# Optimization experiments

Hardware: AMD Instinct MI355X
Metric: run time of the kernel (lower is better)

Reference implementation:

```python
import math
import jax, jax.numpy as jnp
from jax import lax
import numpy as np

D_MODEL = 1024
BATCH = 8
SEQ = 4096
DEPTH = 2
DEC_BATCH = 16
DEC_SEQ = 4096

HEAD_DIM = 64
MIX_WIDTH = D_MODEL
H_A = 4
H_B = 4
H_B_KV = 2
H_C = 4
H_D = 4
DILATED_PATTERNS = ((128, 1), (512, 4), (2048, 16))
T5_BUCKETS = 32
T5_MAX_DIST = 1024
GRID_W = 64
NA_ROWS = 8
NA_COLS = 16
D_Q_LORA = 256
D_KV_LORA = 128
D_NOPE = 64
D_ROPE = 32
D_V = 64
ROPE_THETA = 10000.0
QBLOCK = 128
D_FF = -(-8 * D_MODEL // (3 * 256)) * 256
IN_SIZES = (H_A * HEAD_DIM, H_A * HEAD_DIM, H_A * HEAD_DIM,
            H_B * HEAD_DIM, H_B_KV * HEAD_DIM, H_B_KV * HEAD_DIM,
            H_C * HEAD_DIM, H_C * HEAD_DIM, H_C * HEAD_DIM,
            D_Q_LORA, D_KV_LORA, D_ROPE)
D_IN = sum(IN_SIZES)
N_GROUPS = 4
GROUP_WIDTH = MIX_WIDTH // N_GROUPS
RMS_EPS = 1e-6
NEG_INF = -1e30


def rms_norm(x, g):
    xf = x.astype(jnp.float32)
    y = xf * lax.rsqrt(jnp.mean(xf * xf, axis=-1, keepdims=True) + RMS_EPS)
    return (y * g.astype(jnp.float32)).astype(x.dtype)


def rope_angles(pos, dim):
    inv = 1.0 / (ROPE_THETA ** (jnp.arange(0, dim, 2, dtype=jnp.float32) / dim))
    return pos.astype(jnp.float32)[:, None] * inv[None, :]


def apply_rope(x, ang):
    x1, x2 = jnp.split(x, 2, axis=-1)
    cos = jnp.cos(ang)[:, None, :].astype(x.dtype)
    sin = jnp.sin(ang)[:, None, :].astype(x.dtype)
    return jnp.concatenate([x1 * cos - x2 * sin, x1 * sin + x2 * cos], axis=-1)


def t5_bucket(rel):
    nb = T5_BUCKETS // 2
    max_exact = nb // 2
    n = jnp.abs(rel)
    n_f = jnp.maximum(n, max_exact).astype(jnp.float32)
    large = max_exact + (jnp.log(n_f / max_exact) / math.log(T5_MAX_DIST / max_exact)
                         * (nb - max_exact)).astype(jnp.int32)
    large = jnp.minimum(large, nb - 1)
    return jnp.where(rel > 0, nb, 0) + jnp.where(n < max_exact, n, large)


def dilated_window_attention(q, k, v, t5_bias):
    B, S, H, Dh = q.shape
    nblk = S // QBLOCK
    scale = Dh ** -0.5
    outs, lses = [], []
    for window, dil in DILATED_PATTERNS:
        half = window // (2 * dil)
        off = jnp.arange(-half, half + 1, dtype=jnp.int32) * dil
        bias = t5_bias[t5_bucket(off)].T.astype(jnp.float32)

        def block(i, off=off, bias=bias):
            qpos = i * QBLOCK + jnp.arange(QBLOCK, dtype=jnp.int32)
            kidx = qpos[:, None] + off[None, :]
            valid = (kidx >= 0) & (kidx < S)
            kidx = jnp.clip(kidx, 0, S - 1)
            qb = lax.dynamic_slice_in_dim(q, i * QBLOCK, QBLOCK, axis=1)
            kg = k[:, kidx]
            vg = v[:, kidx]
            s = jnp.einsum('bqhd,bqkhd->bhqk', qb, kg).astype(jnp.float32) * scale + bias[:, None, :]
            s = jnp.where(valid[None, None], s, NEG_INF)
            m = jnp.max(s, axis=-1, keepdims=True)
            e = jnp.exp(s - m)
            l = jnp.sum(e, axis=-1, keepdims=True)
            o = jnp.einsum('bhqk,bqkhd->bqhd', e.astype(v.dtype), vg).astype(jnp.float32)
            o = o / jnp.transpose(l, (0, 2, 1, 3))
            lse = (m + jnp.log(l))[..., 0]
            return o, lse

        o, lse = lax.map(block, jnp.arange(nblk))
        outs.append(jnp.moveaxis(o, 0, 1).reshape(B, S, H, Dh))
        lses.append(jnp.transpose(lse, (1, 2, 0, 3)).reshape(B, H, S))
    w = jax.nn.softmax(jnp.stack(lses, axis=0), axis=0)
    w = jnp.transpose(w, (0, 1, 3, 2))[..., None]
    return jnp.sum(w * jnp.stack(outs, axis=0), axis=0)


def dense_block_attention(q, k, v):
    B, S, G, R, Dq = q.shape
    Dv = v.shape[-1]
    scale = Dq ** -0.5

    def block(i):
        qb = lax.dynamic_slice_in_dim(q, i * QBLOCK, QBLOCK, axis=1)
        s = jnp.einsum('bqgrd,bkgd->bgrqk', qb, k).astype(jnp.float32) * scale
        p = jax.nn.softmax(s, axis=-1).astype(v.dtype)
        return jnp.einsum('bgrqk,bkgd->bqgrd', p, v)

    o = lax.map(block, jnp.arange(S // QBLOCK))
    return jnp.moveaxis(o, 0, 1).reshape(B, S, G * R, Dv)


def neighborhood_attention(q, k, v, rpb):
    B, S, H, Dh = q.shape
    rows = S // GRID_W
    kr = min(NA_ROWS, rows)
    scale = Dh ** -0.5
    qg = q.reshape(B, rows, GRID_W, H, Dh)
    kg = k.reshape(B, rows, GRID_W, H, Dh)
    vg = v.reshape(B, rows, GRID_W, H, Dh)
    cols = jnp.arange(GRID_W, dtype=jnp.int32)
    cs = jnp.clip(cols - NA_COLS // 2, 0, GRID_W - NA_COLS)
    cidx = cs[:, None] + jnp.arange(NA_COLS, dtype=jnp.int32)[None, :]
    dc = cidx - cols[:, None]

    def row_block(r):
        rs = jnp.clip(r - kr // 2, 0, rows - kr)
        k_rows = lax.dynamic_slice_in_dim(kg, rs, kr, axis=1)
        v_rows = lax.dynamic_slice_in_dim(vg, rs, kr, axis=1)
        k_n = k_rows[:, :, cidx]
        v_n = v_rows[:, :, cidx]
        q_r = lax.dynamic_index_in_dim(qg, r, axis=1, keepdims=False)
        dr = rs + jnp.arange(kr, dtype=jnp.int32) - r
        bias = rpb[:, dr[None, :, None] + NA_ROWS - 1, dc[:, None, :] + NA_COLS - 1]
        s = jnp.einsum('bchd,brckhd->bhcrk', q_r, k_n).astype(jnp.float32) * scale
        s = s + bias.astype(jnp.float32)[None]
        p = jax.nn.softmax(s.reshape(B, H, GRID_W, kr * NA_COLS), axis=-1)
        p = p.reshape(B, H, GRID_W, kr, NA_COLS).astype(v.dtype)
        return jnp.einsum('bhcrk,brckhd->bchd', p, v_n)

    o = lax.map(row_block, jnp.arange(rows))
    return jnp.moveaxis(o, 0, 1).reshape(B, S, H, Dh)


def mixing_layer(h, t5_bias, w_in, b_q_gain, b_k_gain, c_rpb, d_q_gain, d_w_uq,
                 d_kv_gain, d_w_ukv, out_gain, w_out):
    B, S, _ = h.shape
    proj = h @ w_in
    splits = [int(c) for c in np.cumsum(IN_SIZES)[:-1]]
    aq, ak, av, bq, bk, bv, cq, ck, cv, dq, dkv, dkr = jnp.split(proj, splits, axis=-1)

    def heads(t, n):
        return t.reshape(B, S, n, t.shape[-1] // n)

    t = jnp.arange(S, dtype=jnp.int32)

    o_a = dilated_window_attention(heads(aq, H_A), heads(ak, H_A), heads(av, H_A), t5_bias)

    qb = rms_norm(heads(bq, H_B), b_q_gain)
    kb = rms_norm(heads(bk, H_B_KV), b_k_gain)
    ang_r = rope_angles(t // GRID_W, HEAD_DIM // 2)
    ang_c = rope_angles(t % GRID_W, HEAD_DIM // 2)
    hd2 = HEAD_DIM // 2
    qb = jnp.concatenate([apply_rope(qb[..., :hd2], ang_r), apply_rope(qb[..., hd2:], ang_c)], axis=-1)
    kb = jnp.concatenate([apply_rope(kb[..., :hd2], ang_r), apply_rope(kb[..., hd2:], ang_c)], axis=-1)
    qb = qb.reshape(B, S, H_B_KV, H_B // H_B_KV, HEAD_DIM)
    o_b = dense_block_attention(qb, kb, heads(bv, H_B_KV))

    o_c = neighborhood_attention(heads(cq, H_C), heads(ck, H_C), heads(cv, H_C), c_rpb)

    ang_t = rope_angles(t, D_ROPE)
    q_d = (rms_norm(dq, d_q_gain) @ d_w_uq).reshape(B, S, H_D, D_NOPE + D_ROPE)
    q_d = jnp.concatenate([q_d[..., :D_NOPE], apply_rope(q_d[..., D_NOPE:], ang_t)], axis=-1)
    kv_d = (rms_norm(dkv, d_kv_gain) @ d_w_ukv).reshape(B, S, H_D, D_NOPE + D_V)
    k_rope = jnp.broadcast_to(apply_rope(dkr[:, :, None, :], ang_t), (B, S, H_D, D_ROPE))
    k_d = jnp.concatenate([kv_d[..., :D_NOPE], k_rope], axis=-1)
    o_d = dense_block_attention(q_d[:, :, :, None, :], k_d, kv_d[..., D_NOPE:])

    o = jnp.stack([o_a.astype(h.dtype).reshape(B, S, GROUP_WIDTH),
                   o_b.reshape(B, S, GROUP_WIDTH),
                   o_c.reshape(B, S, GROUP_WIDTH),
                   o_d.reshape(B, S, GROUP_WIDTH)], axis=-2)
    o = rms_norm(o, out_gain.reshape(N_GROUPS, GROUP_WIDTH))
    return o.reshape(B, S, MIX_WIDTH) @ w_out


def swiglu(h, w_gate, w_up, w_down):
    return (jax.nn.silu(h @ w_gate) * (h @ w_up)) @ w_down


def trunk(x, t5_bias, norm_mix, w_in, b_q_gain, b_k_gain, c_rpb, d_q_gain, d_w_uq,
          d_kv_gain, d_w_ukv, out_gain, w_out, norm_ffn, w_gate, w_up, w_down, final_norm):
    for l in range(DEPTH):
        h = rms_norm(x, norm_mix[l])
        x = x + mixing_layer(h, t5_bias, w_in[l], b_q_gain[l], b_k_gain[l], c_rpb[l],
                             d_q_gain[l], d_w_uq[l], d_kv_gain[l], d_w_ukv[l],
                             out_gain[l], w_out[l])
        h = rms_norm(x, norm_ffn[l])
        x = x + swiglu(h, w_gate[l], w_up[l], w_down[l])
    return rms_norm(x, final_norm)


def setup_inputs(seed: int = 0) -> dict:
    key = jax.random.key(seed)
    ks = jax.random.split(key, 20)
    f32 = jnp.float32

    def nrm(k, shape, scale):
        return jax.random.normal(k, shape, f32) * scale

    def gain(k, shape):
        return 1.0 + 0.05 * jax.random.normal(k, shape, f32)

    return {
        "x_prompt": nrm(ks[0], (BATCH, SEQ, D_MODEL), 1.0),
        "x_sample": nrm(ks[1], (DEC_BATCH, DEC_SEQ, D_MODEL), 1.0),
        "t5_bias": nrm(ks[2], (T5_BUCKETS, H_A), 0.5),
        "norm_mix": gain(ks[3], (DEPTH, D_MODEL)),
        "w_in": nrm(ks[4], (DEPTH, D_MODEL, D_IN), D_MODEL ** -0.5),
        "b_q_gain": gain(ks[5], (DEPTH, HEAD_DIM)),
        "b_k_gain": gain(ks[6], (DEPTH, HEAD_DIM)),
        "c_rpb": nrm(ks[7], (DEPTH, H_C, 2 * NA_ROWS - 1, 2 * NA_COLS - 1), 0.5),
        "d_q_gain": gain(ks[8], (DEPTH, D_Q_LORA)),
        "d_w_uq": nrm(ks[9], (DEPTH, D_Q_LORA, H_D * (D_NOPE + D_ROPE)), D_Q_LORA ** -0.5),
        "d_kv_gain": gain(ks[10], (DEPTH, D_KV_LORA)),
        "d_w_ukv": nrm(ks[11], (DEPTH, D_KV_LORA, H_D * (D_NOPE + D_V)), D_KV_LORA ** -0.5),
        "out_gain": gain(ks[12], (DEPTH, MIX_WIDTH)),
        "w_out": nrm(ks[13], (DEPTH, MIX_WIDTH, D_MODEL), MIX_WIDTH ** -0.5),
        "norm_ffn": gain(ks[14], (DEPTH, D_MODEL)),
        "w_gate": nrm(ks[15], (DEPTH, D_MODEL, D_FF), D_MODEL ** -0.5),
        "w_up": nrm(ks[16], (DEPTH, D_MODEL, D_FF), D_MODEL ** -0.5),
        "w_down": nrm(ks[17], (DEPTH, D_FF, D_MODEL), D_FF ** -0.5),
        "final_norm": gain(ks[18], (D_MODEL,)),
    }


def reference(x_prompt, x_sample, t5_bias, norm_mix, w_in, b_q_gain, b_k_gain, c_rpb,
              d_q_gain, d_w_uq, d_kv_gain, d_w_ukv, out_gain, w_out, norm_ffn,
              w_gate, w_up, w_down, final_norm):
    y_prompt = trunk(x_prompt, t5_bias, norm_mix, w_in, b_q_gain, b_k_gain, c_rpb, d_q_gain,
                     d_w_uq, d_kv_gain, d_w_ukv, out_gain, w_out, norm_ffn, w_gate, w_up,
                     w_down, final_norm)
    y_sample = trunk(x_sample, t5_bias, norm_mix, w_in, b_q_gain, b_k_gain, c_rpb, d_q_gain,
                     d_w_uq, d_kv_gain, d_w_ukv, out_gain, w_out, norm_ffn, w_gate, w_up,
                     w_down, final_norm)
    return (y_prompt, y_sample)
```

## Files before the change

### kernel.hip

```cpp
#include <hip/hip_runtime.h>
#include <hip/hip_cooperative_groups.h>
#include <cstdio>
#include <cstdint>
namespace cg = cooperative_groups;

#ifndef ONE_LAUNCH
#define ONE_LAUNCH 1
#endif

#define DI __device__ __forceinline__
typedef short bf16x8 __attribute__((ext_vector_type(8)));
typedef short s16x4 __attribute__((ext_vector_type(4)));
typedef float f32x16 __attribute__((ext_vector_type(16)));
typedef float f32x4 __attribute__((ext_vector_type(4)));
typedef float f32x2 __attribute__((ext_vector_type(2)));
typedef unsigned u32x4 __attribute__((ext_vector_type(4)));
typedef unsigned u32x2 __attribute__((ext_vector_type(2)));
typedef __bf16 bf16v2 __attribute__((ext_vector_type(2)));
typedef unsigned short u16;

constexpr int T_TOK = 98304, SEQ = 4096, DM = 1024, DIN = 2464, DINP = 2560, DFF = 2816;
constexpr int NPROMPT = 8 * 4096;
constexpr int NTHR = 512;
constexpr float LOG2E = 1.4426950408889634f;
// ... 219 lines not shown
    if (ASCALE) {
      if ((kt & 3) == 0) {
        const int g = kt >> 2;
#pragma unroll
        for (int pp = 0; pp < 4; ++pp) {
          f32x4 s4 = *(const f32x4*)(ssq + (size_t)(m0 + lrow + 64 * pp) * 16 + 4 * g);
          sc[pp] = rsqrtf((s4[0] + s4[1] + s4[2] + s4[3]) * (1.f / 256.f) + EPS);
        }
      }
#pragma unroll
      for (int pp = 0; pp < 4; ++pp)
#pragma unroll
        for (int e = 0; e < 4; ++e) ra[pp][e] = pack2(bflo(ra[pp][e]) * sc[pp], bfhi(ra[pp][e]) * sc[pp]);
    }
#pragma unroll
    for (int pp = 0; pp < 4; ++pp) *(u32x4*)(As + (buf * BM + lrow + 64 * pp) * GS + kc * 8) = ra[pp];
#pragma unroll
    for (int pp = 0; pp < 4; ++pp) *(u32x4*)(Bs + (buf * 256 + lrow + 64 * pp) * GS + kc * 8) = rb[pp];
  };
  auto compute = [&](int buf) {
    const u16* Ab = As + (buf * BM + wm * 128 + r) * GS + 8 * h;
    const u16* Bb = Bs + (buf * 256 + wn * 64 + r) * GS + 8 * h;
#pragma unroll
    for (int ks = 0; ks < 4; ++ks) {
      bf16x8 b0 = *(const bf16x8*)(Bb + ks * 16);
      bf16x8 b1 = *(const bf16x8*)(Bb + 32 * GS + ks * 16);
#pragma unroll
      for (int tm = 0; tm < TMW; ++tm) {
        bf16x8 a = *(const bf16x8*)(Ab + tm * 32 * GS + ks * 16);
        acc[tm][0] = mfma(a, b0, acc[tm][0]);
        acc[tm][1] = mfma(a, b1, acc[tm][1]);
      }
    }
  };
  gload(0);
  lstore(0, 0);
  if (KT > 1) gload(1);
  __syncthreads();
  for (int kt = 0; kt < KT; ++kt) {
    compute(kt & 1);
    if (kt + 1 < KT) lstore((kt + 1) & 1, kt + 1);
    if (kt + 2 < KT) gload(kt + 2);
    __syncthreads();
  }

  const int wms = __builtin_amdgcn_readfirstlane(wm), wns = __builtin_amdgcn_readfirstlane(wn);
  const int mrow0 = m0 + wms * 128;
  const int nwb = n0 + wns * 64;
  if (ROWNORM) {
#pragma unroll
    for (int tm = 0; tm < TMW; ++tm) {
#pragma unroll
      for (int i = 0; i < 16; ++i) {
        const float rs = rowscale[wms * 128 + 4 * h + 32 * tm + (i & 3) + 8 * (i >> 2)];
        acc[tm][0][i] *= rs; acc[tm][1][i] *= rs;
      }
    }
  }
  if (EPI == EPI_SWIGLU) {
    u16* dw = (u16*)(p.ws + OFF_ACT) + (size_t)mrow0 * DFF + (nwb >> 1);
    const unsigned lo = (unsigned)(4 * h) * DFF + r;
#pragma unroll
    for (int tm = 0; tm < TMW; ++tm) {
#pragma unroll
      for (int i = 0; i < 16; ++i) {
        const float g = acc[tm][0][i], u = acc[tm][1][i];
        const float a = g * __builtin_amdgcn_rcpf(1.f + fexp2(-g * LOG2E)) * u;
        dw[lo + (unsigned)((32 * tm + (i & 3) + 8 * (i >> 2)) * DFF)] = (u16)(pack2(a, 0.f) & 0xffff);
      }
      __builtin_amdgcn_sched_barrier(0);
    }
  } else {
#pragma unroll
    for (int tn = 0; tn < 2; ++tn) {
      const int nb0 = nwb + 32 * tn;
      if (EPI == EPI_RES) {
        const float* xw = (layer == 0 ? (m0 < NPROMPT ? p.x_prompt + (size_t)mrow0 * DM : p.x_sample + (size_t)(mrow0 - NPROMPT) * DM) : p.out + (size_t)mrow0 * DM) + nb0;
        float* ow = p.out + (size_t)mrow0 * DM + nb0;
        const unsigned lo = (unsigned)(4 * h) * DM + r;
#pragma unroll
        for (int tm = 0; tm < TMW; ++tm) {
#pragma unroll
          for (int g4 = 0; g4 < 4; ++g4) {
            float xv[4];
#pragma unroll
            for (int e = 0; e < 4; ++e) xv[e] = xw[lo + (unsigned)((32 * tm + 8 * g4 + e) * DM)];
#pragma unroll
            for (int e = 0; e < 4; ++e) ow[lo + (unsigned)((32 * tm + 8 * g4 + e) * DM)] = xv[e] + acc[tm][tn][4 * g4 + e];
          }
          __builtin_amdgcn_sched_barrier(0);
        }
      } else {
        u16* dw; int ld; bool ok = true;
        if (EPI == EPI_PROJ) { dw = (u16*)(p.ws + OFF_PROJ) + (size_t)mrow0 * DIN + nb0; ld = DIN; ok = (nb0 + r) < DIN; }
        else if (EPI == EPI_UQ) { dw = (u16*)(p.ws + OFF_QD) + (size_t)mrow0 * 384 + nb0; ld = 384; ok = nb0 < 384; }
        else {
          const int head = nb0 >> 7, w = nb0 & 127;
          if (w < 64) { dw = (u16*)(p.ws + OFF_KD) + (size_t)mrow0 * 384 + head * 96 + w; ld = 384; }
          else { dw = (u16*)(p.ws + OFF_VD) + (size_t)mrow0 * 256 + head * 64 + (w - 64); ld = 256; }
        }
        const unsigned lo = (unsigned)(4 * h) * ld + r;
        if (ok) {
#pragma unroll
          for (int tm = 0; tm < TMW; ++tm) {
#pragma unroll
            for (int i = 0; i < 16; ++i) dw[lo + (unsigned)((32 * tm + (i & 3) + 8 * (i >> 2)) * ld)] = (u16)(pack2(acc[tm][tn][i], 0.f) & 0xffff);
            __builtin_amdgcn_sched_barrier(0);
          }
        }
      }
    }
  }
  if (ROWNORM) __syncthreads();
}


typedef float f32x4v __attribute__((ext_vector_type(4)));
constexpr int G8_HT = 128 * 64;
DI int lds_byte8(int r, int c) { const int st = (r >> 4) * 2 + (c >> 5), ob = (r & 15) * 64 + (c & 31) * 2; return st * 1024 + (ob ^ (((ob >> 9) & 1) << 5)); }
DI void stage_rc8(int b, int& R, int& C) { const int st = b >> 10, sb = b & 1023, swz = sb ^ (((sb >> 9) & 1) << 5); R = (st >> 1) * 16 + (swz >> 6); C = (st & 1) * 32 + ((swz & 63) >> 1); }

DI void gemm8_prestage(const u16* __restrict__ A, const u16* __restrict__ Bt, int K, int brow, int bcol, char* smem) {
  u16* shm = (u16*)smem;
  const int tid = opaque_tid();
  int sr0, sc0, sr1, sc1;
  stage_rc8(tid * 16, sr0, sc0);
  stage_rc8(tid * 16 + 8192, sr1, sc1);
  const unsigned go0 = (unsigned)sr0 * K + sc0, go1 = (unsigned)sr1 * K + sc1;
#define G8P_STAGE(P, BASE, br) do { const u16* g_ = (BASE) + (size_t)(br) * K; \
    __builtin_amdgcn_global_load_lds((const unsigned*)(g_ + go0), (__attribute__((address_space(3))) unsigned*)((char*)(P) + tid * 16), 16, 0, 0); \
    __builtin_amdgcn_global_load_lds((const unsigned*)(g_ + go1), (__attribute__((address_space(3))) unsigned*)((char*)(P) + tid * 16 + 8192), 16, 0, 0); } while (0)
  G8P_STAGE(shm + 4 * G8_HT, Bt, bcol); G8P_STAGE(shm, A, brow);
  G8P_STAGE(shm + 5 * G8_HT, Bt, bcol + 128); G8P_STAGE(shm + G8_HT, A, brow + 128);
#undef G8P_STAGE
}

template <int EPI, bool GSCALE = false>
DI void gemm8_tile(const Params& p, int layer, const u16* __restrict__ A, const u16* __restrict__ Bt, int K, int brow, int bcol, char* smem,
                   bool next_valid, int next_brow, int next_bcol) {
  u16* shm = (u16*)smem;
  const int tid = opaque_tid();
  float* gfac = (float*)(smem + 8 * G8_HT * 2);
  if (GSCALE) {
    if (tid < 256) {
      const float* sq = (const float*)(p.ws + OFF_SSQ) + (size_t)(brow + tid) * 16;
      float rs[4];
#pragma unroll
      for (int g = 0; g < 4; ++g) { const f32x4 s4 = *(const f32x4*)(sq + 4 * g); rs[g] = rsqrtf((s4[0] + s4[1] + s4[2] + s4[3]) * (1.f / 256.f) + EPS); }
      gfac[tid] = rs[0] / rs[1]; gfac[256 + tid] = rs[1] / rs[2]; gfac[512 + tid] = rs[2] / rs[3]; gfac[768 + tid] = rs[3];
    }
  }
  const int wid = tid >> 6, lane = tid & 63, wr = wid >> 2, wc = wid & 3, fr = lane & 15, fq = lane >> 4;
  int sr0, sc0, sr1, sc1;
  stage_rc8(tid * 16, sr0, sc0);
  stage_rc8(tid * 16 + 8192, sr1, sc1);
  const unsigned go0 = (unsigned)sr0 * K + sc0, go1 = (unsigned)sr1 * K + sc1;
#define G8_SA(b, hh) (shm + ((b) * 2 + (hh)) * G8_HT)
#define G8_SB(b, hh) (shm + (4 + (b) * 2 + (hh)) * G8_HT)
#define G8_STAGE(P, BASE, br, kt) do { const u16* g_ = (BASE) + (size_t)(br) * K + (size_t)(kt) * 64; \
    __builtin_amdgcn_global_load_lds((const unsigned*)(g_ + go0), (__attribute__((address_space(3))) unsigned*)((char*)(P) + tid * 16), 16, 0, 0); \
    __builtin_amdgcn_global_load_lds((const unsigned*)(g_ + go1), (__attribute__((address_space(3))) unsigned*)((char*)(P) + tid * 16 + 8192), 16, 0, 0); } while (0)
#define G8_LDA(dst, b, hh) _Pragma("unroll") for (int m = 0; m < 4; ++m) _Pragma("unroll") for (int k = 0; k < 2; ++k) \
    dst[m][k] = *reinterpret_cast<const bf16x8*>((char*)G8_SA(b, hh) + lds_byte8(wr * 64 + m * 16 + fr, k * 32 + fq * 8))
#define G8_LDB(dst, b, hh) _Pragma("unroll") for (int n = 0; n < 2; ++n) _Pragma("unroll") for (int k = 0; k < 2; ++k) \
    dst[n][k] = *reinterpret_cast<const bf16x8*>((char*)G8_SB(b, hh) + lds_byte8(wc * 32 + n * 16 + fr, k * 32 + fq * 8))
#define G8_MMA(ai, bj, At_, Bt_) do { __builtin_amdgcn_s_setprio(1); \
    _Pragma("unroll") for (int m = 0; m < 4; ++m) _Pragma("unroll") for (int n = 0; n < 2; ++n) _Pragma("unroll") for (int k = 0; k < 2; ++k) \
      acc[ai][bj][m][n] = __builtin_amdgcn_mfma_f32_16x16x32_bf16(At_[m][k], Bt_[n][k], acc[ai][bj][m][n], 0, 0, 0); \
    __builtin_amdgcn_s_setprio(0); } while (0)
#define G8_WAIT_V(n) asm volatile("s_waitcnt vmcnt(" #n ")" ::: "memory")
#define G8_WAIT_L(n) asm volatile("s_waitcnt lgkmcnt(" #n ")" ::: "memory")
#define G8_BAR __builtin_amdgcn_s_barrier()
#define G8_SCHED __builtin_amdgcn_sched_barrier(0)
  f32x4v acc[2][2][4][2];
#pragma unroll
  for (int a = 0; a < 2; ++a)
#pragma unroll
    for (int b = 0; b < 2; ++b)
#pragma unroll
      for (int m = 0; m < 4; ++m)
#pragma unroll
        for (int n = 0; n < 2; ++n) acc[a][b][m][n] = (f32x4v){0.f, 0.f, 0.f, 0.f};
  bf16x8 At[4][2], B0[2][2], B1[2][2];
  const int nt = K / 64;
  if (wr == 1) G8_BAR;
  G8_WAIT_V(4); G8_BAR;
  G8_STAGE(G8_SB(1, 0), Bt, bcol, 1); G8_STAGE(G8_SA(1, 0), A, brow, 1); G8_STAGE(G8_SB(1, 1), Bt, bcol + 128, 1);
  G8_WAIT_V(6); G8_BAR;
  for (int t = 0; t < nt - 2; t += 2) {
    G8_LDB(B0, 0, 0); G8_SCHED; G8_LDA(At, 0, 0); G8_STAGE(G8_SA(1, 1), A, brow + 128, t + 1);
    G8_WAIT_L(8); G8_BAR; G8_WAIT_L(0); G8_MMA(0, 0, At, B0); G8_BAR; G8_SCHED;
    G8_LDB(B1, 0, 1); G8_STAGE(G8_SB(0, 0), Bt, bcol, t + 2);
    G8_BAR; G8_WAIT_L(0); G8_MMA(0, 1, At, B1); G8_BAR;
    G8_LDA(At, 0, 1); G8_STAGE(G8_SA(0, 0), A, brow, t + 2);
    G8_BAR; G8_WAIT_L(0); G8_MMA(1, 0, At, B0); G8_BAR; G8_SCHED;
    G8_STAGE(G8_SB(0, 1), Bt, bcol + 128, t + 2);
    G8_WAIT_V(6); G8_BAR; G8_MMA(1, 1, At, B1); G8_BAR;
    G8_LDB(B0, 1, 0); G8_SCHED; G8_LDA(At, 1, 0); G8_STAGE(G8_SA(0, 1), A, brow + 128, t + 2);
    G8_WAIT_L(8); G8_BAR; G8_WAIT_L(0); G8_MMA(0, 0, At, B0); G8_BAR; G8_SCHED;
    G8_LDB(B1, 1, 1); G8_STAGE(G8_SB(1, 0), Bt, bcol, t + 3);
    G8_BAR; G8_WAIT_L(0); G8_MMA(0, 1, At, B1); G8_BAR;
    G8_LDA(At, 1, 1); G8_STAGE(G8_SA(1, 0), A, brow, t + 3);
    G8_BAR; G8_WAIT_L(0); G8_MMA(1, 0, At, B0); G8_BAR; G8_SCHED;
    G8_STAGE(G8_SB(1, 1), Bt, bcol + 128, t + 3);
    G8_WAIT_V(6); G8_BAR; G8_MMA(1, 1, At, B1); G8_BAR;
    if (GSCALE && (t & 3) == 2) {
      const float* gf = gfac + (t >> 2) * 256 + wr * 64 + fq * 4;
#pragma unroll
      for (int ai = 0; ai < 2; ++ai)
#pragma unroll
        for (int m = 0; m < 4; ++m) {
          const f32x4 f4 = *(const f32x4*)(gf + ai * 128 + m * 16);
#pragma unroll
          for (int bj = 0; bj < 2; ++bj)
#pragma unroll
            for (int n = 0; n < 2; ++n)
#pragma unroll
              for (int j = 0; j < 4; ++j) acc[ai][bj][m][n][j] *= f4[j];
        }
    }
  }
  { G8_LDB(B0, 0, 0); G8_LDA(At, 0, 0); G8_STAGE(G8_SA(1, 1), A, brow + 128, nt - 1);
    G8_BAR; G8_WAIT_L(0); G8_MMA(0, 0, At, B0); G8_BAR;
    G8_LDB(B1, 0, 1); G8_BAR; G8_WAIT_L(0); G8_MMA(0, 1, At, B1); G8_BAR;
    G8_LDA(At, 0, 1); G8_WAIT_V(4); G8_BAR; G8_WAIT_L(0); G8_MMA(1, 0, At, B0); G8_MMA(1, 1, At, B1); G8_BAR; }
  { G8_LDB(B0, 1, 0); G8_LDA(At, 1, 0); G8_WAIT_V(2); G8_BAR; G8_WAIT_L(0); G8_MMA(0, 0, At, B0); G8_BAR;
    G8_LDB(B1, 1, 1); G8_WAIT_V(0); G8_BAR; G8_WAIT_L(0); G8_MMA(0, 1, At, B1); G8_BAR;
    G8_LDA(At, 1, 1); G8_BAR; G8_WAIT_L(0); G8_MMA(1, 0, At, B0); G8_MMA(1, 1, At, B1); G8_BAR; }
  if (wr == 0) G8_BAR;
  if (GSCALE) {
    const float* gf = gfac + 768 + wr * 64 + fq * 4;
#pragma unroll
    for (int ai = 0; ai < 2; ++ai)
#pragma unroll
      for (int m = 0; m < 4; ++m) {
        const f32x4 f4 = *(const f32x4*)(gf + ai * 128 + m * 16);
#pragma unroll
        for (int bj = 0; bj < 2; ++bj)
#pragma unroll
          for (int n = 0; n < 2; ++n)
#pragma unroll
            for (int j = 0; j < 4; ++j) acc[ai][bj][m][n][j] *= f4[j];
      }
  }
  if (next_valid) gemm8_prestage(A, Bt, K, next_brow, next_bcol, smem);
  const int wrs = __builtin_amdgcn_readfirstlane(wr), wcs = __builtin_amdgcn_readfirstlane(wc);
#pragma unroll
  for (int ai = 0; ai < 2; ++ai) {
    const int mrow0 = brow + ai * 128 + wrs * 64;
#pragma unroll
    for (int bj = 0; bj < 2; ++bj) {
      const int ncol0 = bcol + bj * 128 + wcs * 32;
      if (EPI == EPI_SWIGLU) {
        u16* dw = (u16*)(p.ws + OFF_ACT) + (size_t)mrow0 * DFF + (ncol0 >> 1);
        const unsigned lo = (unsigned)(fq * 4) * DFF + fr;
#pragma unroll
        for (int m = 0; m < 4; ++m) {
#pragma unroll
          for (int j = 0; j < 4; ++j) {
            const float g = acc[ai][bj][m][0][j], u = acc[ai][bj][m][1][j];
            const float a = g * __builtin_amdgcn_rcpf(1.f + fexp2(-g * LOG2E)) * u;
            dw[lo + (unsigned)((m * 16 + j) * DFF)] = (u16)(pack2(a, 0.f) & 0xffff);
          }
        }
        __builtin_amdgcn_sched_barrier(0);
      } else if (EPI == EPI_RES) {
#pragma unroll
        for (int n = 0; n < 2; ++n) {
          const float* xw = (layer == 0 ? (brow < NPROMPT ? p.x_prompt + (size_t)mrow0 * DM : p.x_sample + (size_t)(mrow0 - NPROMPT) * DM) : p.out + (size_t)mrow0 * DM) + ncol0 + n * 16;
          float* ow = p.out + (size_t)mrow0 * DM + ncol0 + n * 16;
          const unsigned lo = (unsigned)(fq * 4) * DM + fr;
#pragma unroll
          for (int m = 0; m < 4; ++m) {
            float xv[4];
#pragma unroll
            for (int j = 0; j < 4; ++j) xv[j] = xw[lo + (unsigned)((m * 16 + j) * DM)];
#pragma unroll
            for (int j = 0; j < 4; ++j) ow[lo + (unsigned)((m * 16 + j) * DM)] = xv[j] + acc[ai][bj][m][n][j];
          }
          __builtin_amdgcn_sched_barrier(0);
        }
      } else {
#pragma unroll
        for (int n = 0; n < 2; ++n) {
          const int nb0 = ncol0 + n * 16;
          if (nb0 < DIN) {
            u16* dw = (u16*)(p.ws + OFF_PROJ) + (size_t)mrow0 * DIN + nb0;
            const unsigned lo = (unsigned)(fq * 4) * DIN + fr;
#pragma unroll
            for (int m = 0; m < 4; ++m)
#pragma unroll
              for (int j = 0; j < 4; ++j) dw[lo + (unsigned)((m * 16 + j) * DIN)] = (u16)(pack2(acc[ai][bj][m][n][j], 0.f) & 0xffff);
          }
          __builtin_amdgcn_sched_barrier(0);
        }
      }
    }
  }
  G8_WAIT_V(0);
  __syncthreads();
}

DI void e1_chunk(const Params& p, int layer, int chunk) {
  const int tid = opaque_tid();
  const int l8 = tid & 7, hv = (tid >> 3) & 7;
  const size_t tok = (size_t)chunk * 8 + (tid >> 6);
  u16* proj = (u16*)(p.ws + OFF_PROJ);
  const int t = (int)(tok & 4095);
  const bool isq = hv < 4, isb = hv < 6, isd = hv == 6;
  const bool act = isb || (isd && l8 < 4);
  const u16* src = proj + tok * DIN + (isq ? 768 + 64 * hv : (isb ? 1024 + 64 * (hv - 4) : 2432)) + (act ? l8 * 8 : 0);
  float x[8];
  {
    u32x4 w = *(const u32x4*)src;
#pragma unroll
    for (int e = 0; e < 4; ++e) { x[2 * e] = bflo(w[e]); x[2 * e + 1] = bfhi(w[e]); }
  }
  float post = 1.f;
  if (isb) {
    float ss = 0.f;
#pragma unroll
    for (int e = 0; e < 8; ++e) ss += x[e] * x[e];
    ss += __shfl_xor(ss, 1); ss += __shfl_xor(ss, 2); ss += __shfl_xor(ss, 4);
    const float rstd = rsqrtf(ss * (1.f / 64.f) + EPS);
    const float* gain = (isq ? p.b_q_gain : p.b_k_gain) + layer * 64 + l8 * 8;
#pragma unroll
    for (int e = 0; e < 8; ++e) x[e] = x[e] * rstd * gain[e];
    if (isq) post = QSCALE64;
  }
  const int pos = isd ? t : ((l8 < 4) ? (t >> 6) : (t & 63));
  const f32x4* rt = (const f32x4*)(p.ws + OFF_ROPE) + (size_t)pos * 8 + (l8 & 1) * 4;
  const float sgn = (l8 & 2) ? 1.f : -1.f;
#pragma unroll
  for (int e2 = 0; e2 < 4; ++e2) {
    const f32x4 cs4 = rt[e2];
#pragma unroll
    for (int q = 0; q < 2; ++q) {
      const int e = 2 * e2 + q;
      const float other = __shfl_xor(x[e], 2);
      x[e] = (x[e] * cs4[2 * q] + sgn * other * cs4[2 * q + 1]) * post;
    }
  }
  u32x4 w;
#pragma unroll
  for (int e = 0; e < 4; ++e) w[e] = pack2(x[2 * e], x[2 * e + 1]);
  if (isb) *(u32x4*)(proj + tok * DIN + (isq ? 768 + 64 * hv : 1024 + 64 * (hv - 4)) + l8 * 8) = w;
  else if (isd && l8 < 4) {
    u16* kd = (u16*)(p.ws + OFF_KD) + tok * 384 + 64 + l8 * 8;
#pragma unroll
    for (int hh = 0; hh < 4; ++hh) *(u32x4*)(kd + hh * 96) = w;
  }
}

template <int MODE>
DI void attn_tile(const Params& p, int layer, int tile, char* smem) {
  constexpr int DQK = (MODE == 3) ? 96 : 64;
  constexpr int NKQ = DQK / 16;
  constexpr int KROW = DQK + 8;
  constexpr int VROW = 72;
  constexpr int KCH = DQK / 8;
  constexpr int KLD = (64 * KCH + NTHR - 1) / NTHR;
  u16* Ks = (u16*)smem;
  u16* Vs = (u16*)(smem + 26624);
  float* tbl = (float*)(smem + 26624 + 18432);

  const int tid = opaque_tid(), lane = tid & 63, wave = tid >> 6, r = lane & 31, h = lane >> 5;
  const int qb = tile & 15, head = (tile >> 4) & 3, seq = tile >> 6;
  const size_t tok0 = (size_t)seq * SEQ;
  const u16* proj = (const u16*)(p.ws + OFF_PROJ);
  const u16 *Qp, *Kp, *Vp;
  int ldq, ldk, ldv;
  if (MODE == 0) { Qp = proj + 64 * head; Kp = proj + 256 + 64 * head; Vp = proj + 512 + 64 * head; ldq = ldk = ldv = DIN; }
  else if (MODE == 1) { Qp = proj + 768 + 64 * head; Kp = proj + 1024 + 64 * (head >> 1); Vp = proj + 1152 + 64 * (head >> 1); ldq = ldk = ldv = DIN; }
  else if (MODE == 2) { Qp = proj + 1280 + 64 * head; Kp = proj + 1536 + 64 * head; Vp = proj + 1792 + 64 * head; ldq = ldk = ldv = DIN; }
  else { Qp = (const u16*)(p.ws + OFF_QD) + 96 * head; Kp = (const u16*)(p.ws + OFF_KD) + 96 * head; Vp = (const u16*)(p.ws + OFF_VD) + 64 * head; ldq = ldk = 384; ldv = 256; }

  int kt0 = 0, kt1 = 64;
  if (MODE == 0) { kt0 = 4 * qb - 16; if (kt0 < 0) kt0 = 0; kt1 = 4 * qb + 20; if (kt1 > 64) kt1 = 64; }
  if (MODE == 2) { int r0 = 4 * qb - 4; r0 = r0 < 0 ? 0 : (r0 > 56 ? 56 : r0); int r1 = 4 * qb + 3 - 4; r1 = r1 < 0 ? 0 : (r1 > 56 ? 56 : r1); kt0 = r0; kt1 = r1 + 8; }

  if (MODE == 0) { const float* src = (const float*)(p.ws + OFF_TBLA) + head * 2560; for (int i = tid; i < 2560; i += NTHR) tbl[i] = src[i]; }
  if (MODE == 2) { const float* src = p.c_rpb + (size_t)(layer * 4 + head) * 465; for (int i = tid; i < 465; i += NTHR) tbl[i] = src[i] * LOG2E; }

  const int qpos = qb * 256 + wave * 32 + r;
  bf16x8 qf[NKQ];
  {
    const u16* qrow = Qp + (tok0 + qpos) * ldq + 8 * h;
#pragma unroll
    for (int d0 = 0; d0 < NKQ; ++d0) qf[d0] = *(const bf16x8*)(qrow + d0 * 16);
  }
  if (MODE == 3) {
    bf16x8 x1 = qf[NKQ - 2], x2 = qf[NKQ - 1];
    const f32x4* rt = (const f32x4*)(p.ws + OFF_ROPE) + (size_t)qpos * 8 + 4 * h;
#pragma unroll
    for (int j2 = 0; j2 < 4; ++j2) {
      const f32x4 cs4 = rt[j2];
#pragma unroll
      for (int e = 0; e < 2; ++e) {
        const int j = 2 * j2 + e;
        const float c = cs4[2 * e], sn = cs4[2 * e + 1];
        float a = __uint_as_float(((unsigned)(u16)x1[j]) << 16), b = __uint_as_float(((unsigned)(u16)x2[j]) << 16);
        unsigned w = pack2(a * c - b * sn, a * sn + b * c);
        x1[j] = (short)(w & 0xffff); x2[j] = (short)(w >> 16);
      }
    }
    qf[NKQ - 2] = x1; qf[NKQ - 1] = x2;
  }

  u32x4 rk0[KLD], rv0, rk1[KLD], rv1;
  const u16* Kt = Kp + tok0 * ldk;
  const u16* Vt = Vp + tok0 * ldv;
  unsigned koff[KLD];
#pragma unroll
  for (int pp = 0; pp < KLD; ++pp) { int c = tid + NTHR * pp; if (c >= 64 * KCH) c = tid; const int row = c / KCH, col = c % KCH; koff[pp] = (unsigned)row * ldk + col * 8; }
  const unsigned voff = (unsigned)(tid >> 3) * ldv + (tid & 7) * 8;
  const int ktl = kt1 - 1;
  auto gload = [&](u32x4 (&rk)[KLD], u32x4& rv, int kt) {
    kt = kt < ktl ? kt : ktl;
#pragma unroll
    for (int pp = 0; pp < KLD; ++pp) rk[pp] = *(const u32x4*)(Kt + (koff[pp] + (unsigned)(kt * 64) * ldk));
    rv = *(const u32x4*)(Vt + (voff + (unsigned)(kt * 64) * ldv));
  };
  auto lstore = [&](u32x4 (&rk)[KLD], u32x4& rv, int buf) {
#pragma unroll
    for (int pp = 0; pp < KLD; ++pp) { const int c = tid + NTHR * pp; if (c < 64 * KCH) { const int row = c / KCH, col = c % KCH; *(u32x4*)(Ks + (buf * 64 + row) * KROW + col * 8) = rk[pp]; } }
    *(u32x4*)(Vs + (buf * 64 + (tid >> 3)) * VROW + (tid & 7) * 8) = rv;
  };

  f32x16 o0, o1, negm;
#pragma unroll
  for (int i = 0; i < 16; ++i) { o0[i] = 0.f; o1[i] = 0.f; negm[i] = 0.f; }
  float mref = 0.f, lsum = 0.f;
  bool started = false;
  int qr = 0, qc = 0, cs = 0, rs = 0;
  if (MODE == 2) { qr = qpos >> 6; qc = qpos & 63; cs = qc - 8; cs = cs < 0 ? 0 : (cs > 48 ? 48 : cs); rs = qr - 4; rs = rs < 0 ? 0 : (rs > 56 ? 56 : rs); }
  const int i16 = lane & 15, qq = i16 >> 2, pp4 = i16 & 3, g16 = (lane >> 4) & 1;

  auto compute = [&](int buf, int kt) {
    bool active = true;
    if (MODE == 2) active = (kt >= rs) && (kt < rs + 8);
    if (active) {
      const u16* Kb = Ks + buf * 64 * KROW + r * KROW + 8 * h;
      const u16* Vb = Vs + buf * 64 * VROW;
      f32x16 s0 = negm, s1 = negm;
#pragma unroll
      for (int d0 = 0; d0 < NKQ; ++d0) {
        bf16x8 k0 = *(const bf16x8*)(Kb + d0 * 16);
        bf16x8 k1 = *(const bf16x8*)(Kb + 32 * KROW + d0 * 16);
        s0 = mfma(k0, qf[d0], s0);
        s1 = mfma(k1, qf[d0], s1);
      }
      if (MODE == 0) {
        const float* tb = tbl + (kt * 64 + 4 * h - qpos + 1280);
#pragma unroll
        for (int i = 0; i < 16; ++i) { s0[i] += tb[(i & 3) + 8 * (i >> 2)]; s1[i] += tb[32 + (i & 3) + 8 * (i >> 2)]; }
      }
      if (MODE == 2) {
        const float* tb = tbl + (kt - qr + 7) * 31 + (15 - qc);
#pragma unroll
        for (int i = 0; i < 16; ++i) {
          const int kc0 = 4 * h + (i & 3) + 8 * (i >> 2), kc1 = kc0 + 32;
          const bool v0 = (kc0 >= cs) && (kc0 < cs + 16), v1 = (kc1 >= cs) && (kc1 < cs + 16);
          const float b0 = tb[v0 ? kc0 : qc], b1 = tb[v1 ? kc1 : qc];
          s0[i] = v0 ? s0[i] + b0 : NEGBIG;
          s1[i] = v1 ? s1[i] + b1 : NEGBIG;
        }
      }
      float ma = __builtin_fmaxf(__builtin_fmaxf(s0[0], s0[1]), s0[2]), mb = __builtin_fmaxf(__builtin_fmaxf(s1[0], s1[1]), s1[2]);
#pragma unroll
      for (int i = 3; i < 15; i += 2) { ma = __builtin_fmaxf(__builtin_fmaxf(ma, s0[i]), s0[i + 1]); mb = __builtin_fmaxf(__builtin_fmaxf(mb, s1[i]), s1[i + 1]); }
      float mt = __builtin_fmaxf(__builtin_fmaxf(ma, s0[15]), s1[15]);
      mt = hmax(__builtin_fmaxf(mt, mb));
      const bool fresh = !started && (mt > -1e29f);
      if (__any(fresh || (started && mt > 8.f))) {
        float delta = 0.f, al = 1.f;
        if (fresh) { delta = mt; started = true; }
        else if (started) { delta = __builtin_fmaxf(mt, 0.f); al = fexp2(-delta); }
        mref += delta;
        lsum *= al;
#pragma unroll
        for (int i = 0; i < 16; ++i) { o0[i] *= al; o1[i] *= al; s0[i] -= delta; s1[i] -= delta; negm[i] = -mref; }
      }
      float ps = 0.f;
#pragma unroll
      for (int i = 0; i < 16; ++i) { s0[i] = fexp2(s0[i]); s1[i] = fexp2(s1[i]); ps += s0[i] + s1[i]; }
      lsum += ps;
#pragma unroll
      for (int c = 0; c < 2; ++c) {
#pragma unroll
        for (int s = 0; s < 2; ++s) {
          u32x4 pw;
          if (c == 0) pw = (u32x4){pack2(s0[8 * s], s0[8 * s + 1]), pack2(s0[8 * s + 2], s0[8 * s + 3]), pack2(s0[8 * s + 4], s0[8 * s + 5]), pack2(s0[8 * s + 6], s0[8 * s + 7])};
          else pw = (u32x4){pack2(s1[8 * s], s1[8 * s + 1]), pack2(s1[8 * s + 2], s1[8 * s + 3]), pack2(s1[8 * s + 4], s1[8 * s + 5]), pack2(s1[8 * s + 6], s1[8 * s + 7])};
          const bf16x8 pf = __builtin_bit_cast(bf16x8, pw);
          const u16* vp = Vb + (32 * c + 16 * s + 4 * h + qq) * VROW + 16 * g16 + 4 * pp4;
          {
            s16x4 lo = tr_read(vp), hi = tr_read(vp + 8 * VROW);
            bf16x8 vf = __builtin_shufflevector(lo, hi, 0, 1, 2, 3, 4, 5, 6, 7);
            o0 = mfma(vf, pf, o0);
          }
          {
            s16x4 lo = tr_read(vp + 32), hi = tr_read(vp + 8 * VROW + 32);
            bf16x8 vf = __builtin_shufflevector(lo, hi, 0, 1, 2, 3, 4, 5, 6, 7);
            o1 = mfma(vf, pf, o1);
          }
        }
      }
    }
  };

  const int ntile = kt1 - kt0;
  gload(rk0, rv0, kt0);
  lstore(rk0, rv0, 0);
  gload(rk0, rv0, kt0 + 1);
  gload(rk1, rv1, kt0 + 2);
  __syncthreads();
  for (int j = 0; j < ntile; j += 2) {
    compute(0, kt0 + j);
    lstore(rk0, rv0, 1);
    gload(rk0, rv0, kt0 + j + 3);
    __syncthreads();
    if (j + 1 >= ntile) break;
    compute(1, kt0 + j + 1);
    lstore(rk1, rv1, 0);
    gload(rk1, rv1, kt0 + j + 4);
    __syncthreads();
  }
  lsum = hsum(lsum);
  const float inv = 1.f / lsum;
  float sq = 0.f;
#pragma unroll
  for (int i = 0; i < 16; ++i) { o0[i] *= inv; o1[i] *= inv; sq += o0[i] * o0[i] + o1[i] * o1[i]; }
  sq = hsum(sq);
  if (h == 0) ((float*)(p.ws + OFF_SSQ))[(tok0 + qpos) * 16 + MODE * 4 + head] = sq;
  u16* op = (u16*)(p.ws + OFF_ACTB) + (tok0 + qpos) * DM + MODE * 256 + head * 64 + 4 * h;
#pragma unroll
  for (int g4 = 0; g4 < 4; ++g4) {
    u32x2 w0 = {pack2(o0[4 * g4], o0[4 * g4 + 1]), pack2(o0[4 * g4 + 2], o0[4 * g4 + 3])};
    u32x2 w1 = {pack2(o1[4 * g4], o1[4 * g4 + 1]), pack2(o1[4 * g4 + 2], o1[4 * g4 + 3])};
    *(u32x2*)(op + 8 * g4) = w0;
    *(u32x2*)(op + 32 + 8 * g4) = w1;
  }
}


DI bool sb_tile(int bid, int nb, int it, int NT, int& mt, int& nt) {
  const int G = nb >> 3, x = bid & 7, l = bid >> 3;
  const int s = l + it * G;
  const int sb = (s >> 5) * 8 + x, w = s & 31;
  const int NG = NT >> 1;
  if (sb >= 24 * NG) return false;
  const int mg = sb / NG, ng = sb - mg * NG;
  mt = mg * 16 + (w >> 1); nt = ng * 2 + (w & 1);
  return true;
}

DI bool att_tile_index(int bid, int nb, int it, int& tile) {
  if (nb != 256) { tile = bid + it * nb; return tile < 1536; }
  const int x = bid & 7, l = bid >> 3;
  const int pair = 2 * (it * 8 + x) + (l >> 4);
  tile = pair * 16 + ((l + 3 * it) & 15);
  return pair < 96;
}

template <int EPI, bool GSCALE = false>
DI void gemm8_phase(const Params& p, int layer, const u16* A, const u16* Bt, int K, int NT, char* smem) {
  const int bid = blockIdx.x, nb = gridDim.x;
  int mt, nt;
  bool have = sb_tile(bid, nb, 0, NT, mt, nt);
  if (have) gemm8_prestage(A, Bt, K, mt * 256, nt * 256, smem);
  for (int it = 0; have; ++it) {
    int mt2 = 0, nt2 = 0;
    const bool have2 = sb_tile(bid, nb, it + 1, NT, mt2, nt2);
    gemm8_tile<EPI, GSCALE>(p, layer, A, Bt, K, mt * 256, nt * 256, smem, have2, mt2 * 256, nt2 * 256);
    have = have2; mt = mt2; nt = nt2;
  }
}

constexpr int NPHASE = 17;
constexpr int MT = T_TOK / 256;

DI void run_phase(const Params& p, int ph, char* smem) {
  const int bid = blockIdx.x, nb = gridDim.x;
  u16* wtb = (u16*)(p.ws + OFF_WT);
  const u16* actb = (const u16*)(p.ws + OFF_ACTB);
  if (ph == 0) {
    for (int j = bid; j < 128; j += nb) rope_tab_build(p.ws, j * NTHR + opaque_tid());
    for (int j = bid; j < WJ_TOTAL; j += nb) wprep_job(p, j, smem);
    for (int rb = bid; rb < T_TOK / 8; rb += nb) norm_rows(p, 0, rb, 0);
    return;
  }
  if (ph == 16) { for (int rb = bid; rb < T_TOK / 8; rb += nb) norm_rows(p, 1, rb, 1); return; }
  const int layer = (ph - 1) >> 3, sub = (ph - 1) & 7;
  const u16* wl = wtb + (size_t)layer * WT_LAYER;
  switch (sub) {
    case 0:
      gemm8_phase<EPI_PROJ>(p, layer, actb, wl + WT_IN, 1024, 10, smem);
      break;
    case 1:
      for (int c = bid; c < T_TOK / 8; c += nb) e1_chunk(p, layer, c);
      for (int t = bid; t < MT * 2; t += nb) { const int nt = t & 1, mt = t >> 1; gemm_tile<EPI_UQ, false, true>(p, layer, (const u16*)(p.ws + OFF_PROJ) + 2048, DIN, wl + WT_UQ, 256, mt * 256, nt * 256, smem); }
      for (int t = bid; t < MT * 2; t += nb) { const int nt = t & 1, mt = t >> 1; gemm_tile<EPI_UKV, false, true>(p, layer, (const u16*)(p.ws + OFF_PROJ) + 2304, DIN, wl + WT_UKV, 128, mt * 256, nt * 256, smem); }
      break;
    case 2:
      for (int it = 0, t; att_tile_index(bid, nb, it, t); ++it) attn_tile<3>(p, layer, t, smem);
      for (int it = 0, t; att_tile_index(bid, nb, it, t); ++it) attn_tile<1>(p, layer, t, smem);
      for (int it = 0, t; att_tile_index(bid, nb, it, t); ++it) attn_tile<0>(p, layer, t, smem);
      for (int it = 0, t; att_tile_index(bid, nb, it, t); ++it) attn_tile<2>(p, layer, t, smem);
      break;
    case 3:
      gemm8_phase<EPI_RES, true>(p, layer, actb, wl + WT_OUT, 1024, 4, smem);
      break;
    case 4:
      for (int rb = bid; rb < T_TOK / 8; rb += nb) norm_rows(p, 1, rb, 0);
      break;
    case 5:
      gemm8_phase<EPI_SWIGLU>(p, layer, actb, wl + WT_GU, 1024, 22, smem);
      break;
    case 6:
      gemm8_phase<EPI_RES>(p, 1, (const u16*)(p.ws + OFF_ACT), wl + WT_DN, DFF, 4, smem);
      break;
    case 7:
      for (int rb = bid; rb < T_TOK / 8; rb += nb) norm_rows(p, 1, rb, 0);
      break;
  }
}

__global__ void __launch_bounds__(NTHR, 2) mega(Params p, int ph_lo, int ph_hi) {
  __shared__ __attribute__((aligned(16))) char smem[SMEM_BYTES];
  cg::grid_group grid = cg::this_grid();
  for (int ph = ph_lo; ph < ph_hi; ++ph) {
    if (ph > ph_lo) grid.sync();
    run_phase(p, ph, smem);
#ifdef DUPMASK
    if (ph >= 1 && ph < 16 && ((DUPMASK >> ((ph - 1) & 7)) & 1)) { grid.sync(); run_phase(p, ph, smem); }
#endif
  }
}

extern "C" void kernel_launch(void* const* d_in, const int* in_sizes, int n_in, void* d_out, int out_size, void* d_ws, size_t ws_size, hipStream_t stream) {
  Params p{};
  p.x_prompt = (const float*)d_in[0]; p.x_sample = (const float*)d_in[1]; p.t5_bias = (const float*)d_in[2]; p.norm_mix = (const float*)d_in[3];
  p.w_in = (const float*)d_in[4]; p.b_q_gain = (const float*)d_in[5]; p.b_k_gain = (const float*)d_in[6]; p.c_rpb = (const float*)d_in[7];
  p.d_q_gain = (const float*)d_in[8]; p.d_w_uq = (const float*)d_in[9]; p.d_kv_gain = (const float*)d_in[10]; p.d_w_ukv = (const float*)d_in[11];
  p.out_gain = (const float*)d_in[12]; p.w_out = (const float*)d_in[13]; p.norm_ffn = (const float*)d_in[14]; p.w_gate = (const float*)d_in[15];
  p.w_up = (const float*)d_in[16]; p.w_down = (const float*)d_in[17]; p.final_norm = (const float*)d_in[18];
  p.out = (float*)d_out; p.ws = (char*)d_ws;
  if (ws_size < WS_NEED) { fprintf(stderr, "workspace too small: %zu < %zu\n", ws_size, (size_t)WS_NEED); return; }
  static int grid_blocks = 0;
  if (!grid_blocks) {
    int dev = 0, cus = 0, per_cu = 0;
    hipGetDevice(&dev);
    hipDeviceGetAttribute(&cus, hipDeviceAttributeMultiprocessorCount, dev);
    hipOccupancyMaxActiveBlocksPerMultiprocessor(&per_cu, mega, NTHR, 0);
    if (per_cu < 1) per_cu = 1;
    if (per_cu > 1) per_cu = 1;
    grid_blocks = cus * per_cu;
  }
#if ONE_LAUNCH
  int lo = 0, hi = NPHASE;
  void* args[] = {&p, &lo, &hi};
  hipError_t e = hipLaunchCooperativeKernel((void*)mega, dim3(grid_blocks), dim3(NTHR), args, 0, stream);
  if (e != hipSuccess) fprintf(stderr, "cooperative launch failed: %s (grid %d)\n", hipGetErrorString(e), grid_blocks);
#else
  for (int ph = 0; ph < NPHASE; ++ph) hipLaunchKernelGGL(mega, dim3(grid_blocks), dim3(NTHR), 0, stream, p, ph, ph + 1);
#endif
}
```

Before: 9.925 ms.

## Restructure QK-norm/rope to one thread per head row and hoist V reads

The e1 QK-norm plus rotary pass now gives each thread a whole 64-wide head row, or the 32-wide MLA rope slice, instead of splitting a row over 8 lanes. This removes the cross-lane shuffles for the RMS reduction and the rope partner exchange. The cost is more registers per thread and strided per-thread global accesses. In the attention inner loop, all eight transposed V fragments are now read from LDS before the QK MFMAs, so LDS latency can overlap compute, at the price of extra VGPRs.

```diff
diff --git a/kernel.hip b/kernel.hip
--- a/kernel.hip
+++ b/kernel.hip
@@ -545,53 +545,64 @@
 }
 
 DI void e1_chunk(const Params& p, int layer, int chunk) {
-  const int tid = opaque_tid();
-  const int l8 = tid & 7, hv = (tid >> 3) & 7;
-  const size_t tok = (size_t)chunk * 8 + (tid >> 6);
+  const int j = chunk & 7;
+  const size_t tok = (size_t)(chunk >> 3) * NTHR + opaque_tid();
+  if (j == 7) return;
   u16* proj = (u16*)(p.ws + OFF_PROJ);
   const int t = (int)(tok & 4095);
-  const bool isq = hv < 4, isb = hv < 6, isd = hv == 6;
-  const bool act = isb || (isd && l8 < 4);
-  const u16* src = proj + tok * DIN + (isq ? 768 + 64 * hv : (isb ? 1024 + 64 * (hv - 4) : 2432)) + (act ? l8 * 8 : 0);
-  float x[8];
-  {
-    u32x4 w = *(const u32x4*)src;
-#pragma unroll
-    for (int e = 0; e < 4; ++e) { x[2 * e] = bflo(w[e]); x[2 * e + 1] = bfhi(w[e]); }
-  }
-  float post = 1.f;
-  if (isb) {
+  if (j < 6) {
+    u16* ptr = proj + tok * DIN + (j < 4 ? 768 + 64 * j : 1024 + 64 * (j - 4));
+    const float* gain = (j < 4 ? p.b_q_gain : p.b_k_gain) + layer * 64;
+    const float post = j < 4 ? QSCALE64 : 1.f;
+    float x[64];
     float ss = 0.f;
 #pragma unroll
-    for (int e = 0; e < 8; ++e) ss += x[e] * x[e];
-    ss += __shfl_xor(ss, 1); ss += __shfl_xor(ss, 2); ss += __shfl_xor(ss, 4);
+    for (int c = 0; c < 8; ++c) {
+      u32x4 w = *(const u32x4*)(ptr + c * 8);
+#pragma unroll
+      for (int e = 0; e < 4; ++e) { x[c * 8 + 2 * e] = bflo(w[e]); x[c * 8 + 2 * e + 1] = bfhi(w[e]); }
+    }
+#pragma unroll
+    for (int d = 0; d < 64; ++d) ss += x[d] * x[d];
     const float rstd = rsqrtf(ss * (1.f / 64.f) + EPS);
-    const float* gain = (isq ? p.b_q_gain : p.b_k_gain) + layer * 64 + l8 * 8;
-#pragma unroll
-    for (int e = 0; e < 8; ++e) x[e] = x[e] * rstd * gain[e];
-    if (isq) post = QSCALE64;
-  }
-  const int pos = isd ? t : ((l8 < 4) ? (t >> 6) : (t & 63));
-  const f32x4* rt = (const f32x4*)(p.ws + OFF_ROPE) + (size_t)pos * 8 + (l8 & 1) * 4;
-  const float sgn = (l8 & 2) ? 1.f : -1.f;
-#pragma unroll
-  for (int e2 = 0; e2 < 4; ++e2) {
-    const f32x4 cs4 = rt[e2];
-#pragma unroll
-    for (int q = 0; q < 2; ++q) {
-      const int e = 2 * e2 + q;
-      const float other = __shfl_xor(x[e], 2);
-      x[e] = (x[e] * cs4[2 * q] + sgn * other * cs4[2 * q + 1]) * post;
-    }
-  }
-  u32x4 w;
-#pragma unroll
-  for (int e = 0; e < 4; ++e) w[e] = pack2(x[2 * e], x[2 * e + 1]);
-  if (isb) *(u32x4*)(proj + tok * DIN + (isq ? 768 + 64 * hv : 1024 + 64 * (hv - 4)) + l8 * 8) = w;
-  else if (isd && l8 < 4) {
-    u16* kd = (u16*)(p.ws + OFF_KD) + tok * 384 + 64 + l8 * 8;
-#pragma unroll
-    for (int hh = 0; hh < 4; ++hh) *(u32x4*)(kd + hh * 96) = w;
+    __builtin_amdgcn_sched_barrier(0);
+#pragma unroll
+    for (int c = 0; c < 4; ++c) {
+#pragma unroll
+      for (int d = 0; d < 16; ++d) x[c * 16 + d] = x[c * 16 + d] * rstd * gain[c * 16 + d];
+      __builtin_amdgcn_sched_barrier(0);
+    }
+    const int prow = t >> 6, pcol = t & 63;
+    { float* xa = x; float* xb = x + 16; ROPE16(p.ws, prow, xa, xb); }
+    __builtin_amdgcn_sched_barrier(0);
+    { float* xa = x + 32; float* xb = x + 48; ROPE16(p.ws, pcol, xa, xb); }
+    __builtin_amdgcn_sched_barrier(0);
+#pragma unroll
+    for (int c = 0; c < 8; ++c) {
+      u32x4 w;
+#pragma unroll
+      for (int e = 0; e < 4; ++e) w[e] = pack2(x[c * 8 + 2 * e] * post, x[c * 8 + 2 * e + 1] * post);
+      *(u32x4*)(ptr + c * 8) = w;
+    }
+  } else {
+    const u16* src = proj + tok * DIN + 2432;
+    float x[32];
+#pragma unroll
+    for (int c = 0; c < 4; ++c) {
+      u32x4 w = *(const u32x4*)(src + c * 8);
+#pragma unroll
+      for (int e = 0; e < 4; ++e) { x[c * 8 + 2 * e] = bflo(w[e]); x[c * 8 + 2 * e + 1] = bfhi(w[e]); }
+    }
+    { float* xa = x; float* xb = x + 16; ROPE16(p.ws, t, xa, xb); }
+    u16* kd = (u16*)(p.ws + OFF_KD) + tok * 384 + 64;
+#pragma unroll
+    for (int c = 0; c < 4; ++c) {
+      u32x4 w;
+#pragma unroll
+      for (int e = 0; e < 4; ++e) w[e] = pack2(x[c * 8 + 2 * e], x[c * 8 + 2 * e + 1]);
+#pragma unroll
+      for (int hh = 0; hh < 4; ++hh) *(u32x4*)(kd + hh * 96 + c * 8) = w;
+    }
   }
 }
 
@@ -685,6 +696,13 @@
     if (active) {
       const u16* Kb = Ks + buf * 64 * KROW + r * KROW + 8 * h;
       const u16* Vb = Vs + buf * 64 * VROW;
+      bf16x8 vf[8];
+#pragma unroll
+      for (int cs2 = 0; cs2 < 4; ++cs2) {
+        const u16* vp = Vb + (16 * cs2 + 4 * h + qq) * VROW + 16 * g16 + 4 * pp4;
+        { s16x4 lo = tr_read(vp), hi = tr_read(vp + 8 * VROW); vf[2 * cs2] = __builtin_shufflevector(lo, hi, 0, 1, 2, 3, 4, 5, 6, 7); }
+        { s16x4 lo = tr_read(vp + 32), hi = tr_read(vp + 8 * VROW + 32); vf[2 * cs2 + 1] = __builtin_shufflevector(lo, hi, 0, 1, 2, 3, 4, 5, 6, 7); }
+      }
       f32x16 s0 = negm, s1 = negm;
 #pragma unroll
       for (int d0 = 0; d0 < NKQ; ++d0) {
@@ -736,17 +754,8 @@
           if (c == 0) pw = (u32x4){pack2(s0[8 * s], s0[8 * s + 1]), pack2(s0[8 * s + 2], s0[8 * s + 3]), pack2(s0[8 * s + 4], s0[8 * s + 5]), pack2(s0[8 * s + 6], s0[8 * s + 7])};
           else pw = (u32x4){pack2(s1[8 * s], s1[8 * s + 1]), pack2(s1[8 * s + 2], s1[8 * s + 3]), pack2(s1[8 * s + 4], s1[8 * s + 5]), pack2(s1[8 * s + 6], s1[8 * s + 7])};
           const bf16x8 pf = __builtin_bit_cast(bf16x8, pw);
-          const u16* vp = Vb + (32 * c + 16 * s + 4 * h + qq) * VROW + 16 * g16 + 4 * pp4;
-          {
-            s16x4 lo = tr_read(vp), hi = tr_read(vp + 8 * VROW);
-            bf16x8 vf = __builtin_shufflevector(lo, hi, 0, 1, 2, 3, 4, 5, 6, 7);
-            o0 = mfma(vf, pf, o0);
-          }
-          {
-            s16x4 lo = tr_read(vp + 32), hi = tr_read(vp + 8 * VROW + 32);
-            bf16x8 vf = __builtin_shufflevector(lo, hi, 0, 1, 2, 3, 4, 5, 6, 7);
-            o1 = mfma(vf, pf, o1);
-          }
+          o0 = mfma(vf[2 * (2 * c + s)], pf, o0);
+          o1 = mfma(vf[2 * (2 * c + s) + 1], pf, o1);
         }
       }
     }
@@ -841,7 +850,7 @@
       gemm8_phase<EPI_PROJ>(p, layer, actb, wl + WT_IN, 1024, 10, smem);
       break;
     case 1:
-      for (int c = bid; c < T_TOK / 8; c += nb) e1_chunk(p, layer, c);
+      for (int c = bid; c < (T_TOK / NTHR) * 8; c += nb) e1_chunk(p, layer, c);
       for (int t = bid; t < MT * 2; t += nb) { const int nt = t & 1, mt = t >> 1; gemm_tile<EPI_UQ, false, true>(p, layer, (const u16*)(p.ws + OFF_PROJ) + 2048, DIN, wl + WT_UQ, 256, mt * 256, nt * 256, smem); }
       for (int t = bid; t < MT * 2; t += nb) { const int nt = t & 1, mt = t >> 1; gemm_tile<EPI_UKV, false, true>(p, layer, (const u16*)(p.ws + OFF_PROJ) + 2304, DIN, wl + WT_UKV, 128, mt * 256, nt * 256, smem); }
       break;
```

After: 9.855 ms. About the same (-0.7%).
